# Performance work log

Hardware: AMD Instinct MI355X
Metric: run time of the kernel (lower is better)

The kernel has to match this reference:

```python
import math
import jax
import jax.numpy as jnp
from jax import lax

D_MODEL = 1024
BATCH = 32
SEQ = 256
DEPTH = 2
DEC_BATCH = 4
DEC_SEQ = 1024
PAST_LEN = 256

GRID_W = 64
N_ATTN = 4
DH_ATTN = 64
W_ATTN = N_ATTN * 2 * DH_ATTN
N_FOUR = 4
DG_FOUR = 128
W_FOUR = N_FOUR * DG_FOUR
N_MLSTM = 4
DH_MLSTM = 128
W_MLSTM = N_MLSTM * DH_MLSTM
N_GATE = 4 * N_MLSTM
P_IN = 3 * W_ATTN + W_FOUR + 4 * W_MLSTM + N_GATE
SPLIT_AT = (W_ATTN, 2 * W_ATTN, 3 * W_ATTN, 3 * W_ATTN + W_FOUR,
            3 * W_ATTN + W_FOUR + W_MLSTM, 3 * W_ATTN + W_FOUR + 2 * W_MLSTM,
            3 * W_ATTN + W_FOUR + 3 * W_MLSTM, 3 * W_ATTN + W_FOUR + 4 * W_MLSTM)
N_BRANCH = 3
D_FF = 2816
N_MOD = 9
CHUNK = 64
Q_BLOCK = 128
ROPE_BASE = 10000.0
ROPE_AXIS_PAIRS = DH_ATTN // 4
ATTN_SCALE = DH_ATTN ** -0.5
MLSTM_K_SCALE = DH_MLSTM ** -0.5
EPS = 1e-6


def rms_norm(x, g):
    xf = x.astype(jnp.float32)
    y = xf * lax.rsqrt(jnp.mean(xf * xf, axis=-1, keepdims=True) + EPS)
    return (y * g.astype(jnp.float32)).astype(x.dtype)


def modulate(x, shift, scale):
    return x * (1 + scale[:, None, :]) + shift[:, None, :]


def adaln(cvec, w, b):
    m = jax.nn.silu(cvec) @ w + b
    return jnp.split(m, N_MOD, axis=-1)


def swiglu(u, w_in, w_out):
    a, g = jnp.split(u @ w_in, 2, axis=-1)
    return (jax.nn.silu(a) * g) @ w_out


def grid_rope(n_tok):
    rows = n_tok // GRID_W
    row = jnp.repeat(jnp.arange(rows, dtype=jnp.float32), GRID_W)
    col = (jnp.arange(n_tok) % GRID_W).astype(jnp.float32)
    inv = ROPE_BASE ** (-jnp.arange(ROPE_AXIS_PAIRS, dtype=jnp.float32) / ROPE_AXIS_PAIRS)
    ang = jnp.concatenate([row[:, None] * inv, col[:, None] * inv], axis=-1)
    return jnp.cos(ang), jnp.sin(ang)


def apply_rope(x, cos, sin):
    B, H, T, _ = x.shape
    xm = x.reshape(B, H, T, 2, DH_ATTN)
    c = cos[:, None, :].astype(x.dtype)
    s = sin[:, None, :].astype(x.dtype)
    half = DH_ATTN // 2
    x1, x2 = xm[..., :half], xm[..., half:]
    out = jnp.concatenate([x1 * c - x2 * s, x1 * s + x2 * c], axis=-1)
    return out.reshape(B, H, T, 2 * DH_ATTN)


def diff_lambda(lam_p, lam_init):
    lp = lam_p.astype(jnp.float32)
    return jnp.exp(jnp.sum(lp[0] * lp[1])) - jnp.exp(jnp.sum(lp[2] * lp[3])) + lam_init


def diff_attention(q, k, v, lam, lam_init, g_sub):
    B, H, Tq, _ = q.shape
    nb = Tq // Q_BLOCK
    k1, k2 = k[..., :DH_ATTN], k[..., DH_ATTN:]

    def block(qb):
        s1 = jnp.einsum('bhqd,bhkd->bhqk', qb[..., :DH_ATTN], k1).astype(jnp.float32) * ATTN_SCALE
        s2 = jnp.einsum('bhqd,bhkd->bhqk', qb[..., DH_ATTN:], k2).astype(jnp.float32) * ATTN_SCALE
        p = jax.nn.softmax(s1, axis=-1) - lam * jax.nn.softmax(s2, axis=-1)
        return jnp.einsum('bhqk,bhkd->bhqd', p.astype(v.dtype), v)

    qs = jnp.moveaxis(q.reshape(B, H, nb, Q_BLOCK, 2 * DH_ATTN), 2, 0)
    o = lax.map(block, qs)
    o = jnp.moveaxis(o, 0, 2).reshape(B, H, Tq, 2 * DH_ATTN)
    return rms_norm(o, g_sub) * (1.0 - lam_init)


def fourier_mix(z):
    B, T, _ = z.shape
    zg = z.reshape(B, T, N_FOUR, DG_FOUR).astype(jnp.float32)
    f = jnp.fft.fft2(zg, axes=(1, 3), norm='ortho').real
    return f.reshape(B, T, W_FOUR).astype(z.dtype)


def mlstm_scan(q, k, v, ig, lf, C0, n0, m0):
    B, H, T, D = q.shape
    nc = T // CHUNK

    def chunks(a):
        return jnp.moveaxis(a.reshape((B, H, nc, CHUNK) + a.shape[3:]), 2, 0)

    lower = jnp.tril(jnp.ones((CHUNK, CHUNK), dtype=bool))

    def step(carry, xs):
        C, n, m = carry
        qc, kc, vc, ic, fc = xs
        b = jnp.cumsum(fc, axis=-1)
        logw = jnp.where(lower, b[..., :, None] - b[..., None, :] + ic[..., None, :], -jnp.inf)
        prev = b + m[..., None]
        m_t = jnp.maximum(prev, jnp.max(logw, axis=-1))
        w = jnp.exp(logw - m_t[..., None])
        sp = jnp.exp(prev - m_t)
        s = jnp.einsum('bhtd,bhsd->bhts', qc, kc) * w
        num = sp[..., None] * jnp.einsum('bhvk,bhtk->bhtv', C, qc) + jnp.einsum('bhts,bhsv->bhtv', s, vc)
        den = sp * jnp.einsum('bhk,bhtk->bht', n, qc) + jnp.sum(s, axis=-1)
        h = num / jnp.maximum(jnp.abs(den), jnp.exp(-m_t))[..., None]
        m_new = m_t[..., -1]
        wl = jnp.exp(b[..., -1:] - b + ic - m_new[..., None])
        decay = jnp.exp(b[..., -1] + m - m_new)
        C_new = decay[..., None, None] * C + jnp.einsum('bhs,bhsv,bhsk->bhvk', wl, vc, kc)
        n_new = decay[..., None] * n + jnp.einsum('bhs,bhsk->bhk', wl, kc)
        return (C_new, n_new, m_new), h

    (C1, n1, m1), hs = lax.scan(step, (C0, n0, m0),
                                (chunks(q), chunks(k), chunks(v), chunks(ig), chunks(lf)))
    return jnp.moveaxis(hs, 0, 2).reshape(B, H, T, D), (C1, n1, m1)


def mlstm_bidirectional(q, k, v, ig_f, lf_f, ig_b, lf_b, C0, n0, m0):
    h_f, (Cf, nf, mf) = mlstm_scan(q, k, v, ig_f, lf_f, C0[:, 0], n0[:, 0], m0[:, 0])

    def rev(a):
        return jnp.flip(a, axis=2)

    h_b, (Cb, nb, mb) = mlstm_scan(rev(q), rev(k), rev(v), rev(ig_b), rev(lf_b),
                                   C0[:, 1], n0[:, 1], m0[:, 1])
    return h_f + rev(h_b), (jnp.stack([Cf, Cb], axis=1), jnp.stack([nf, nb], axis=1),
                            jnp.stack([mf, mb], axis=1))


def token_mixer(u, lp, lam_init, ctx):
    B, T, _ = u.shape
    z = u @ lp['w_in']
    za_q, za_k, za_v, zf, zm_q, zm_k, zm_v, zm_o, zg = jnp.split(z, SPLIT_AT, axis=-1)

    def attn_heads(a):
        return a.reshape(B, T, N_ATTN, 2 * DH_ATTN).transpose(0, 2, 1, 3)

    q, k, v = attn_heads(za_q), attn_heads(za_k), attn_heads(za_v)
    if ctx is None:
        q_use, k_use, v_use = q, k, v
    else:
        k_ctx, v_ctx, C0, n0, m0 = ctx
        cos, sin = grid_rope(T)
        q_use = apply_rope(q, cos, sin)
        k_use = jnp.concatenate([k_ctx.astype(k.dtype), apply_rope(k, cos, sin)], axis=2)
        v_use = jnp.concatenate([v_ctx.astype(v.dtype), v], axis=2)
    lam = diff_lambda(lp['attn_lambda'], lam_init)
    a_out = diff_attention(q_use, k_use, v_use, lam, lam_init, lp['g_attn_sub'])
    a_out = a_out.transpose(0, 2, 1, 3).reshape(B, T, W_ATTN)

    f_out = fourier_mix(zf)

    def mlstm_heads(a):
        return a.reshape(B, T, N_MLSTM, DH_MLSTM).transpose(0, 2, 1, 3).astype(jnp.float32)

    mq, mk, mv = mlstm_heads(zm_q), mlstm_heads(zm_k) * MLSTM_K_SCALE, mlstm_heads(zm_v)
    gates = (zg + lp['b_mgate']).astype(jnp.float32).reshape(B, T, 4, N_MLSTM).transpose(2, 0, 3, 1)
    ig_f, lf_f = gates[0], jax.nn.log_sigmoid(gates[1])
    ig_b, lf_b = gates[2], jax.nn.log_sigmoid(gates[3])
    if ctx is None:
        C0 = jnp.zeros((B, 2, N_MLSTM, DH_MLSTM, DH_MLSTM), jnp.float32)
        n0 = jnp.zeros((B, 2, N_MLSTM, DH_MLSTM), jnp.float32)
        m0 = jnp.zeros((B, 2, N_MLSTM), jnp.float32)
    h, (C1, n1, m1) = mlstm_bidirectional(mq, mk, mv, ig_f, lf_f, ig_b, lf_b,
                                          C0.astype(jnp.float32), n0.astype(jnp.float32),
                                          m0.astype(jnp.float32))
    h = rms_norm(h, lp['g_mlstm']).transpose(0, 2, 1, 3).reshape(B, T, W_MLSTM).astype(u.dtype)
    m_out = h * jax.nn.sigmoid(zm_o)

    gb = jax.nn.sigmoid(u @ lp['w_branch_gate']).reshape(B, T, N_BRANCH, D_MODEL)
    merged = (gb[:, :, 0] * (a_out @ lp['w_br_attn'])
              + gb[:, :, 1] * (f_out @ lp['w_br_four'])
              + gb[:, :, 2] * (m_out @ lp['w_br_mlstm']))
    out = merged @ lp['w_out']
    if ctx is None:
        dt = u.dtype
        return out, (k, v, C1.astype(dt), n1.astype(dt), m1.astype(dt))
    return out, None


def trunk_layer(x, mods, lp, lam_init, ctx):
    sh1, sc1, gt1, sh2, sc2, gt2, sh3, sc3, gt3 = mods
    g = lp['g_norm']
    u = modulate(rms_norm(x, g[0]), sh1, sc1)
    x = x + 0.5 * gt1[:, None, :] * swiglu(u, lp['w_ffn1_in'], lp['w_ffn1_out'])
    u = modulate(rms_norm(x, g[1]), sh2, sc2)
    y, ctx_out = token_mixer(u, lp, lam_init, ctx)
    x = x + gt2[:, None, :] * y
    u = modulate(rms_norm(x, g[2]), sh3, sc3)
    x = x + 0.5 * gt3[:, None, :] * swiglu(u, lp['w_ffn2_in'], lp['w_ffn2_out'])
    return x, ctx_out


def setup_inputs(seed: int = 0) -> dict:
    key = jax.random.key(seed)
    ks = jax.random.split(key, 32)
    D = D_MODEL

    def nrm(k, shape, scale):
        return scale * jax.random.normal(k, shape, jnp.float32)

    is_forget = jnp.array([False, True, False, True])
    b_in_gate = nrm(ks[16], (DEPTH, 4, N_MLSTM), 0.1)
    b_fg_gate = 3.0 + 3.0 * jax.random.uniform(ks[17], (DEPTH, 4, N_MLSTM), jnp.float32)
    b_mgate = jnp.where(is_forget[None, :, None], b_fg_gate, b_in_gate).reshape(DEPTH, N_GATE)
    return {
        'x_prompt': nrm(ks[0], (BATCH, SEQ, D), 1.0),
        'x_sample': nrm(ks[1], (DEC_BATCH, DEC_SEQ, D), 1.0),
        'cache_k': nrm(ks[2], (DEC_BATCH, DEPTH, N_ATTN, PAST_LEN, 2 * DH_ATTN), 1.0),
        'cache_v': nrm(ks[3], (DEC_BATCH, DEPTH, N_ATTN, PAST_LEN, 2 * DH_ATTN), 1.0),
        'state_C': nrm(ks[4], (DEC_BATCH, DEPTH, 2, N_MLSTM, DH_MLSTM, DH_MLSTM), 0.3),
        'state_n': nrm(ks[5], (DEC_BATCH, DEPTH, 2, N_MLSTM, DH_MLSTM), 0.3),
        'state_m': nrm(ks[6], (DEC_BATCH, DEPTH, 2, N_MLSTM), 1.0),
        'c': nrm(ks[7], (DEC_BATCH, D), 1.0),
        'c_ctx': nrm(ks[8], (D,), 1.0),
        'w_ada': nrm(ks[9], (DEPTH, D, N_MOD * D), 0.5 * D ** -0.5),
        'b_ada': nrm(ks[10], (DEPTH, N_MOD * D), 0.02),
        'g_norm': 1.0 + nrm(ks[11], (DEPTH, 3, D), 0.02),
        'w_ffn1_in': nrm(ks[12], (DEPTH, D, 2 * D_FF), D ** -0.5),
        'w_ffn1_out': nrm(ks[13], (DEPTH, D_FF, D), D_FF ** -0.5),
        'w_ffn2_in': nrm(ks[14], (DEPTH, D, 2 * D_FF), D ** -0.5),
        'w_ffn2_out': nrm(ks[15], (DEPTH, D_FF, D), D_FF ** -0.5),
        'w_in': nrm(ks[18], (DEPTH, D, P_IN), D ** -0.5),
        'b_mgate': b_mgate,
        'attn_lambda': nrm(ks[19], (DEPTH, 4, DH_ATTN), 0.1),
        'g_attn_sub': 1.0 + nrm(ks[20], (DEPTH, 2 * DH_ATTN), 0.02),
        'g_mlstm': 1.0 + nrm(ks[21], (DEPTH, DH_MLSTM), 0.02),
        'w_branch_gate': nrm(ks[22], (DEPTH, D, N_BRANCH * D), D ** -0.5),
        'w_br_attn': nrm(ks[23], (DEPTH, W_ATTN, D), W_ATTN ** -0.5),
        'w_br_four': nrm(ks[24], (DEPTH, W_FOUR, D), W_FOUR ** -0.5),
# ... rest of the reference not shown
```

## Files before the change

### kernel.hip

```cpp
#include <hip/hip_runtime.h>
#include <hip/hip_cooperative_groups.h>
#include <cstdio>
namespace cg = cooperative_groups;

typedef unsigned short u16;
typedef short bf16x8 __attribute__((ext_vector_type(8)));
typedef short bf16x4 __attribute__((ext_vector_type(4)));
typedef float f32x4 __attribute__((ext_vector_type(4)));
#define LAS __attribute__((address_space(3)))

constexpr int D = 1024, NTOK = 12288, NCTX = 8192, DFF = 2816, PIN = 4112, NBIG = 7936, ZLD = 3584, GBLD = 3072;
constexpr int LDS_BYTES = 131072;
#ifndef PROBE
#define PROBE 0
#endif
constexpr float EPS = 1e-6f;
constexpr size_t O_Y = 0, O_CK = 12582912, O_CV = 20971520, O_SC = 29360128, O_SN = 37748736, O_SM = 37814272;

struct Params {
  const float *x_prompt, *x_sample, *cache_k, *cache_v, *state_C, *state_n, *state_m, *c, *c_ctx, *w_ada, *b_ada, *g_norm,
      *w_ffn1_in, *w_ffn1_out, *w_ffn2_in, *w_ffn2_out, *w_in, *b_mgate, *attn_lambda, *g_attn_sub, *g_mlstm, *w_branch_gate,
      *w_br_attn, *w_br_four, *w_br_mlstm, *w_out, *g_final;
  float* out;
  u16 *wt_ffn1_in, *wt_ffn1_out, *wt_ffn2_in, *wt_ffn2_out, *wt_big, *wt_br, *wt_out;
  u16 *u, *zA, *gb, *Yt, *brin, *hdir, *cs1024, *cs256;
  float *mods, *gate, *rope, *lam, *part;
  unsigned* ctr;
};

typedef float f32x2_ __attribute__((ext_vector_type(2)));
typedef __bf16 bf16v2_ __attribute__((ext_vector_type(2)));
__device__ __forceinline__ unsigned cvt_pk_bf16(float lo, float hi) { f32x2_ v = {lo, hi}; bf16v2_ r = __builtin_convertvector(v, bf16v2_); return __builtin_bit_cast(unsigned, r); }
__device__ __forceinline__ u16 f2bf(float f) { return (u16)cvt_pk_bf16(f, 0.f); }
typedef unsigned u32x4 __attribute__((ext_vector_type(4)));
typedef unsigned u32x2 __attribute__((ext_vector_type(2)));
__device__ __forceinline__ float bf2f(u16 h) { return __uint_as_float(((unsigned)h) << 16); }
__device__ __forceinline__ int tid_opaque() { int t = threadIdx.x; asm volatile("" : "+v"(t)); return t; }
__device__ __forceinline__ float sigmoidf_(float x) { return __builtin_amdgcn_rcpf(1.f + __builtin_amdgcn_exp2f(-1.4426950408889634f * x)); }
__device__ __forceinline__ int cond_of(int row) { return row < NCTX ? 0 : 1 + ((row - NCTX) >> 10); }
__device__ __forceinline__ float lam_init_of(int l) { return l == 0 ? 0.2f : (0.8f - 0.6f * 0.74081822068f); }


#define XB_TMO      128
#define XB_XCNT(j)  (256  + 64 * (j))
#define XB_XSUB(j)  (1280 + 64 * (j))
#define XB_XGEN(j)  (2304 + 64 * (j))
#define XB_TOP      3328
#define XB_TOPGEN   3392
#define XCD_BAR_WORDS 3456
#define XB_CTR      3520
#define XB_PCNT     3584
#define BAR_TOTAL_WORDS 4096
#define XB_SPIN_CAP (1u << 18)
__device__ __forceinline__ unsigned xb_ld(unsigned* p)              { return __hip_atomic_load(p, __ATOMIC_RELAXED, __HIP_MEMORY_SCOPE_AGENT); }
__device__ __forceinline__ unsigned xb_add(unsigned* p, unsigned v) { return __hip_atomic_fetch_add(p, v, __ATOMIC_RELAXED, __HIP_MEMORY_SCOPE_AGENT); }
__device__ __forceinline__ unsigned xb_xcc_id() { return (unsigned)__builtin_amdgcn_s_getreg((3 << 11) | 20) & 0xFu; }
#define XB_SPIN(cond, bar) do { unsigned _sp = 0; while (cond) { __builtin_amdgcn_s_sleep(1); \
    if ((++_sp & 255u) == 0u) { if (xb_ld(&(bar)[XB_TMO])) break; if (_sp > XB_SPIN_CAP) { atomicAdd(&(bar)[XB_TMO], 1u); break; } } } } while (0)
struct XcdBarrier { unsigned* bar; unsigned x; volatile LAS unsigned* st; };
__device__ __forceinline__ XcdBarrier xcd_barrier_post(unsigned* bar, volatile LAS unsigned* st) {
  XcdBarrier b; b.bar = bar; b.x = xb_xcc_id(); b.st = st;
  if (threadIdx.x == 0) (void)xb_add(&bar[XB_XCNT(b.x)], 1u);
  return b;
}
__device__ __forceinline__ void xcd_barrier_complete(unsigned* bar, unsigned x, unsigned& nloc, unsigned& nx) {
  const unsigned G = gridDim.x * gridDim.y * gridDim.z;
  unsigned sum, cnt, mine, sp = 0u;
  for (;;) {
    sum = 0u; cnt = 0u; mine = 0u;
#pragma unroll
    for (unsigned j = 0; j < 16; ++j) { const unsigned c = xb_ld(&bar[XB_XCNT(j)]); sum += c; cnt += (c > 0u) ? 1u : 0u; mine = (j == x) ? c : mine; }
    if (sum == G) break;
    __builtin_amdgcn_s_sleep(1);
    if ((++sp & 255u) == 0u) { if (xb_ld(&bar[XB_TMO])) break; if (sp > XB_SPIN_CAP) { atomicAdd(&bar[XB_TMO], 1u); break; } }
  }
  nloc = mine > 0u ? mine : 1u; nx = cnt > 0u ? cnt : 1u;
}
__device__ __forceinline__ void xcd_barrier(const XcdBarrier& b) {
  asm volatile("s_waitcnt vmcnt(0)" ::: "memory");
  __syncthreads();
  if (threadIdx.x == 0) {
    unsigned* bar = b.bar;
    __builtin_amdgcn_s_waitcnt(0);
    unsigned nloc = b.st[0], nx = b.st[1];
    if (nloc == 0u) { xcd_barrier_complete(bar, b.x, nloc, nx); b.st[0] = nloc; b.st[1] = nx; }
    const unsigned old = xb_add(&bar[XB_XSUB(b.x)], 1u);
    const unsigned gen = old / nloc;
    if (old + 1u == (gen + 1u) * nloc) {
      __builtin_amdgcn_fence(__ATOMIC_RELEASE, "agent");
      asm volatile("s_waitcnt vmcnt(0)" ::: "memory");
      const unsigned og = xb_add(&bar[XB_TOP], 1u);
      const unsigned tg = og / nx;
      if (og + 1u == (tg + 1u) * nx) xb_add(&bar[XB_TOPGEN], 1u);
      else XB_SPIN(xb_ld(&bar[XB_TOPGEN]) == tg, bar);
      __builtin_amdgcn_fence(__ATOMIC_ACQUIRE, "agent");
      xb_add(&bar[XB_XGEN(b.x)], 1u);
      asm volatile("s_waitcnt vmcnt(0)" ::: "memory");
    } else {
      XB_SPIN(xb_ld(&bar[XB_XGEN(b.x)]) == gen, bar);
      __builtin_amdgcn_fence(__ATOMIC_ACQUIRE, "agent");
      asm volatile("s_waitcnt vmcnt(0)" ::: "memory");
    }
  }
  __syncthreads();
}

constexpr int BM = 256, BK = 64, HALF = 128, HTB = HALF * BK * 2;
__device__ __forceinline__ int lds_byte(int r, int c) { const int st = (r >> 4) * 2 + (c >> 5), rr = r & 15, cc = c & 31, ob = rr * 64 + cc * 2; return st * 1024 + (ob ^ (((ob >> 9) & 1) << 5)); }
__device__ __forceinline__ void stage_rc(int b, int& R, int& C) { const int st = b / 1024, sb = b % 1024, swz = sb ^ (((sb >> 9) & 1) << 5); R = (st >> 1) * 16 + swz / 64; C = (st & 1) * 32 + (swz % 64) / 2; }
__device__ __forceinline__ int perm32(int rho) { const int n = rho >> 4, i = rho & 15; return 8 * (i >> 2) + 4 * n + (i & 3); }

struct GUnit { const char* A; const char* B; int pm, pn, aux; };

__device__ __forceinline__ bool tile_order(int L, int nM, int nN, int& pm, int& pn) {
  const int nwg = nM * nN; if (L >= nwg) return false;
  int wgid = L; { const int q = nwg / 8, r = nwg % 8, xcd = wgid % 8, off = wgid / 8; wgid = (xcd < r ? xcd * (q + 1) : r * (q + 1) + (xcd - r) * q) + off; }
  const int nig = 8 * nN, gid = wgid / nig, fm = gid * 8, gsz = (nM - fm) < 8 ? (nM - fm) : 8;
  pm = fm + ((wgid % nig) % gsz); pn = (wgid % nig) / gsz; return true;
}

template <class Sched, class Epi>
__device__ __forceinline__ void gemm_phase(LAS unsigned char* lds, const int lda, const int ldb, const int K, const Sched& S, const Epi& E) {
  const int tid = tid_opaque(), wid = __builtin_amdgcn_readfirstlane(tid >> 6), lane = tid & 63, wr = wid >> 2, wc = wid & 3, fr = lane & 15, fq = lane >> 4;
  const int nt = K / BK;
  unsigned voffA[2], voffB[2];
#pragma unroll
  for (int i = 0; i < 2; ++i) { int R, C; stage_rc(tid * 16 + i * 8192, R, C); const int Rb = (R & ~31) + perm32(R & 31);
    voffA[i] = (unsigned)(R * lda + C) * 2u; voffB[i] = (unsigned)(Rb * ldb + C) * 2u; }
  const size_t kstep = (size_t)(BK * 2);
  const size_t hstepA = (size_t)HALF * lda * 2, hstepB = (size_t)HALF * ldb * 2;
  const unsigned ldsw = (unsigned)wid * 1024u;
  const int aoff = lds_byte(wr * 64 + fr, fq * 8), boff = lds_byte(wc * 32 + fr, fq * 8);
#define PG8_SA(b, h) (((b) * 2 + (h)) * HTB)
#define PG8_SB(b, h) ((4 + (b) * 2 + (h)) * HTB)
#define PG8_STAGE(bufoff, gbase, voff) do { _Pragma("unroll") for (int _i = 0; _i < 2; ++_i) \
// ... 164 lines not shown
    __syncthreads();
    if (tid == 0) {
      __hip_atomic_fetch_add(cnt + un.pm, 1u, __ATOMIC_RELAXED, __HIP_MEMORY_SCOPE_AGENT);
      unsigned sp = 0;
      while (__hip_atomic_load(cnt + un.pm, __ATOMIC_RELAXED, __HIP_MEMORY_SCOPE_AGENT) < 4u) { __builtin_amdgcn_s_sleep(1); if (++sp > (1u << 22)) break; }
    }
    __syncthreads();
    if (tid < 256) { float t = 0.f;
#pragma unroll
      for (int q = 0; q < 4; ++q) t += __hip_atomic_load(slot + q * 256 + tid, __ATOMIC_RELAXED, __HIP_MEMORY_SCOPE_AGENT);
      rs[tid] = rsqrtf(t * (1.f / 1024.f) + EPS); }
    __syncthreads();
    const float* md = mdn + cond * 9216 + col0; const float* gnp = gn + col0;
    f32x4 gw[2][2], sh[2][2];
#pragma unroll
    for (int bj = 0; bj < 2; ++bj)
#pragma unroll
      for (int n = 0; n < 2; ++n) { gw[bj][n] = *(const f32x4*)(gnp + bj * HALF + n * 4);
        if (!fin) { gw[bj][n] *= (1.f + *(const f32x4*)(md + 1024 + bj * HALF + n * 4)); sh[bj][n] = *(const f32x4*)(md + bj * HALF + n * 4); } }
#pragma unroll
    for (int ai = 0; ai < 2; ++ai)
#pragma unroll
      for (int m = 0; m < 4; ++m) { const int rl = ai * HALF + wr * 64 + m * 16 + fr; const float rstd = rs[rl]; const unsigned eo = (unsigned)((un.pm * BM + rl) * D + col0);
#pragma unroll
        for (int bj = 0; bj < 2; ++bj) {
          if (fin) { *(f32x4*)(x + (eo + bj * HALF)) = acc[ai][bj][m][0] * rstd * gw[bj][0]; *(f32x4*)(x + (eo + bj * HALF + 4)) = acc[ai][bj][m][1] * rstd * gw[bj][1]; }
          else *(bf16x8*)(u + (eo + bj * HALF)) = pack8(acc[ai][bj][m][0] * rstd * gw[bj][0] + sh[bj][0], acc[ai][bj][m][1] * rstd * gw[bj][1] + sh[bj][1]); } }
  }
};
struct EpiBig {
  static constexpr bool AFTER_DRAIN = false;
  u16 *zA, *gb, *Yt; float* out; int l; float* gate; const float* bmg;
  __device__ __forceinline__ void operator()(const f32x4 (&acc)[2][2][4][2], const GUnit& u, int wr, int wc, int fr, int fq) const {
    const int row0 = u.pm * BM + wr * 64 + fr; const int pn = u.pn; const int colw = wc * 32 + fq * 8;
#pragma unroll
    for (int ai = 0; ai < 2; ++ai)
#pragma unroll
      for (int m = 0; m < 4; ++m) {
        const int row = row0 + ai * HALF + m * 16;
#pragma unroll
        for (int bj = 0; bj < 2; ++bj) {
          const int c = pn * BM + bj * HALF + colw;
          f32x4 v0 = acc[ai][bj][m][0], v1 = acc[ai][bj][m][1];
          if (pn < 6) {
            *(bf16x8*)(zA + (size_t)row * ZLD + c) = pack8(v0, v1);
            if (pn >= 2 && row < NCTX) {
              const int cc = (c - 512) & 511, hh = cc >> 7, d = cc & 127, b = row >> 8, t = row & 255;
              float* o = out + (pn < 4 ? O_CK : O_CV) + ((((size_t)(b * 2 + l) * 4 + hh) * 256 + t) * 128 + d);
              *(f32x4*)o = v0; *(f32x4*)(o + 4) = v1;
            }
          } else if (pn < 10) {
            const int cp = c - 1536, g = cp >> 8, j = cp & 255, cs = j >> 7, np = j & 127;
            u16* base;
            if (row < NCTX) { const int b = row >> 8, t = row & 255; base = Yt + (size_t)b * 512 * 512 + (size_t)(g * 128 + np) * 512 + cs * 256 + t;
#pragma unroll
              for (int q = 0; q < 4; ++q) { base[(size_t)q * 512] = f2bf(v0[q]); base[(size_t)(q + 4) * 512] = f2bf(v1[q]); }
            } else { const int rr = row - NCTX, b = rr >> 10, t = rr & 1023; base = Yt + (size_t)32 * 512 * 512 + (size_t)b * 512 * 2048 + (size_t)(g * 128 + np) * 2048 + cs * 1024 + t;
#pragma unroll
              for (int q = 0; q < 4; ++q) { base[(size_t)q * 2048] = f2bf(v0[q]); base[(size_t)(q + 4) * 2048] = f2bf(v1[q]); }
            }
          } else if (pn < 18) {
            if (pn == 12 || pn == 13) { v0 *= 0.08838834764831845f; v1 *= 0.08838834764831845f; }
            if (pn >= 16) {
#pragma unroll
              for (int q = 0; q < 4; ++q) { v0[q] = sigmoidf_(v0[q]); v1[q] = sigmoidf_(v1[q]); }
            }
            *(bf16x8*)(zA + (size_t)row * ZLD + (c - 1024)) = pack8(v0, v1);
          } else if (pn < 30) {
#pragma unroll
            for (int q = 0; q < 4; ++q) { v0[q] = sigmoidf_(v0[q]); v1[q] = sigmoidf_(v1[q]); }
            *(bf16x8*)(gb + (size_t)row * GBLD + (c - 4608)) = pack8(v0, v1);
          } else if (bj == 0 && wc == 0 && fq < 2) {
#pragma unroll
            for (int q = 0; q < 8; ++q) { const int j = fq * 8 + q; float a = (q < 4 ? v0[q] : v1[q - 4]) + bmg[l * 16 + j];
              if ((j >> 2) & 1) a = fminf(a, 0.f) - log1pf(__expf(-fabsf(a)));
              gate[(size_t)row * 16 + j] = a; }
          }
        }
      }
  }
};
struct EpiBranch {
  static constexpr bool AFTER_DRAIN = false;
  float* tmp; const u16* gb; u16* merged;
  __device__ __forceinline__ void operator()(const f32x4 (&acc)[2][2][4][2], const GUnit& u, int wr, int wc, int fr, int fq) const {
    const int row0 = u.pm * BM + wr * 64 + fr, col0 = u.pn * BM + wc * 32 + fq * 8; const int br = u.aux;
#pragma unroll
    for (int ai = 0; ai < 2; ++ai)
#pragma unroll
      for (int mp = 0; mp < 2; ++mp) {
        bf16x8 g8[2][2]; f32x4 tv[2][2][2];
#pragma unroll
        for (int mm = 0; mm < 2; ++mm)
#pragma unroll
          for (int bj = 0; bj < 2; ++bj) { const int row = row0 + ai * HALF + (mp * 2 + mm) * 16, c = col0 + bj * HALF;
            g8[mm][bj] = *(const bf16x8*)(gb + (size_t)row * GBLD + br * D + c);
            if (br > 0) { const float* tp = tmp + (size_t)row * D + c; tv[mm][bj][0] = *(const f32x4*)tp; tv[mm][bj][1] = *(const f32x4*)(tp + 4); } }
#pragma unroll
        for (int mm = 0; mm < 2; ++mm)
#pragma unroll
          for (int bj = 0; bj < 2; ++bj) { const int row = row0 + ai * HALF + (mp * 2 + mm) * 16, c = col0 + bj * HALF; const int m = mp * 2 + mm;
            f32x4 r0, r1;
#pragma unroll
            for (int q = 0; q < 4; ++q) { r0[q] = bf2f((u16)g8[mm][bj][q]) * acc[ai][bj][m][0][q]; r1[q] = bf2f((u16)g8[mm][bj][q + 4]) * acc[ai][bj][m][1][q]; }
            if (br > 0) { r0 += tv[mm][bj][0]; r1 += tv[mm][bj][1]; }
            float* tp = tmp + (size_t)row * D + c;
            if (br < 2) { *(f32x4*)tp = r0; *(f32x4*)(tp + 4) = r1; }
            else *(bf16x8*)(merged + (size_t)row * D + c) = pack8(r0, r1); }
      }
  }
};
struct EpiFour {
  static constexpr bool AFTER_DRAIN = false;
  u16* fo; float scale;
  __device__ __forceinline__ void operator()(const f32x4 (&acc)[2][2][4][2], const GUnit& u, int wr, int wc, int fr, int fq) const {
    const int row0 = u.pm + wr * 64 + fr, col0 = u.pn * BM + wc * 32 + fq * 8;
#pragma unroll
    for (int ai = 0; ai < 2; ++ai)
#pragma unroll
      for (int m = 0; m < 4; ++m)
#pragma unroll
        for (int bj = 0; bj < 2; ++bj)
          *(bf16x8*)(fo + (size_t)(row0 + ai * HALF + m * 16) * 512 + col0 + bj * HALF) = pack8(acc[ai][bj][m][0] * scale, acc[ai][bj][m][1] * scale);
  }
};

struct TrJob { const float* src; u16* dst; int lds_, ldd, k0, ns0, nd0, mode; };
__device__ __forceinline__ void tr_decode(const Params& p, int l, int j, TrJob& t) {
  t.mode = 0;
  if (j < 352 || (j >= 528 && j < 880)) { const bool second = j >= 528; const int q = second ? j - 528 : j; const int kt = q / 22, nb = q % 22;
    t.src = (second ? p.w_ffn2_in : p.w_ffn1_in) + (size_t)l * D * 2 * DFF; t.dst = second ? p.wt_ffn2_in : p.wt_ffn1_in; t.lds_ = 2 * DFF; t.ldd = D; t.k0 = kt * 64; t.ns0 = nb * 256; t.nd0 = 0; t.mode = 1; }
  else if (j < 528 || (j >= 880 && j < 1056)) { const bool second = j >= 880; const int q = second ? j - 880 : j - 352; const int kt = q >> 2, nb = q & 3;
    t.src = (second ? p.w_ffn2_out : p.w_ffn1_out) + (size_t)l * DFF * D; t.dst = second ? p.wt_ffn2_out : p.wt_ffn1_out; t.lds_ = D; t.ldd = DFF; t.k0 = kt * 64; t.ns0 = nb * 256; t.nd0 = t.ns0; }
  else if (j < 1280) { const int q = j - 1056, kt = q / 14, nb = q % 14; t.src = p.w_in + (size_t)l * D * PIN; t.dst = p.wt_big; t.lds_ = PIN; t.ldd = D; t.k0 = kt * 64;
    if (nb < 6) { t.ns0 = nb * 256; t.nd0 = t.ns0; } else { t.ns0 = 2048 + (nb - 6) * 256; t.nd0 = t.ns0 + 512; } }
  else if (j < 1472) { const int q = j - 1280, kt = q / 12, nb = q % 12; t.src = p.w_branch_gate + (size_t)l * D * 3 * D; t.dst = p.wt_big; t.lds_ = 3 * D; t.ldd = D; t.k0 = kt * 64; t.ns0 = nb * 256; t.nd0 = 4608 + t.ns0; }
  else if (j < 1568) { const int q = j - 1472, br = q >> 5, jj = q & 31, kt = jj >> 2, nb = jj & 3;
    t.src = (br == 0 ? p.w_br_attn : br == 1 ? p.w_br_four : p.w_br_mlstm) + (size_t)l * 512 * D; t.dst = p.wt_br + (size_t)br * D * 512; t.lds_ = D; t.ldd = 512; t.k0 = kt * 64; t.ns0 = nb * 256; t.nd0 = t.ns0; }
  else { const int q = j - 1568, kt = q >> 2, nb = q & 3; t.src = p.w_out + (size_t)l * D * D; t.dst = p.wt_out; t.lds_ = D; t.ldd = D; t.k0 = kt * 64; t.ns0 = nb * 256; t.nd0 = t.ns0; }
}
__device__ __forceinline__ void tr_load(const TrJob& t, int tid, f32x4 (&r)[8]) {
#pragma unroll
  for (int i = 0; i < 8; ++i) { const int idx = tid + i * 512, kk = idx >> 6, c4 = idx & 63; r[i] = *(const f32x4*)(t.src + (size_t)(t.k0 + kk) * t.lds_ + t.ns0 + c4 * 4); }
}

__device__ void wf_job(const Params& p, int l, int job, LAS float* sm) {
  const int tid = tid_opaque();
  const int g = job >> 5, kb = (job >> 1) & 15, jh = job & 1; LAS float* W = sm; LAS float* ct = sm + 64 * 129;
  __syncthreads();
  for (int i = tid; i < 64 * 32; i += 512) { const int kk = i >> 5, c4 = i & 31;
    const float4 v = *(const float4*)(p.w_in + ((size_t)l * D + kb * 64 + kk) * PIN + 1536 + g * 128 + c4 * 4);
    LAS float* s = W + kk * 129 + c4 * 4; s[0] = v.x; s[1] = v.y; s[2] = v.z; s[3] = v.w; }
  if (tid < 128) ct[tid] = cospif((float)tid / 64.f);
  __syncthreads();
  const int kk = tid & 63, jg = tid >> 6; float a[16];
#pragma unroll
  for (int q = 0; q < 16; ++q) a[q] = 0.f;
  const int jbase = jh * 128 + jg * 16;
  for (int c = 0; c < 128; ++c) { const float w = W[kk * 129 + c];
#pragma unroll
    for (int q = 0; q < 16; ++q) { const int j = jbase + q; const int idx = jh ? ((c * (j - 128) - 32) & 127) : ((c * j) & 127); a[q] += w * ct[idx]; } }
#pragma unroll
  for (int q = 0; q < 16; ++q) p.wt_big[(size_t)(1536 + g * 256 + jbase + q) * D + kb * 64 + kk] = f2bf(a[q]);
}

__device__ void mods_job(const Params& p, int job, LAS float* sm) {
  const int tid = tid_opaque();
  const int l = job / 72, cb = job % 72; LAS float* sc = sm; LAS float* part = sm + 5 * 1024;
  __syncthreads();
  for (int i = tid; i < 5 * 1024; i += 512) { const int ci = i >> 10, k = i & 1023; const float v = ci == 0 ? p.c_ctx[k] : p.c[(ci - 1) * D + k]; sc[i] = v * sigmoidf_(v); }
  __syncthreads();
  const int cg4 = tid & 31, kp = tid >> 5; f32x4 a[5];
#pragma unroll
  for (int ci = 0; ci < 5; ++ci) a[ci] = (f32x4){0.f, 0.f, 0.f, 0.f};
  const float* wp = p.w_ada + ((size_t)l * D + kp * 64) * 9216 + cb * 128 + cg4 * 4;
#pragma unroll 8
  for (int k = 0; k < 64; ++k) { const f32x4 w = *(const f32x4*)(wp + (size_t)k * 9216);
#pragma unroll
    for (int ci = 0; ci < 5; ++ci) a[ci] += sc[ci * 1024 + kp * 64 + k] * w; }
#pragma unroll
  for (int ci = 0; ci < 5; ++ci)
#pragma unroll
    for (int q = 0; q < 4; ++q) part[(kp * 5 + ci) * 128 + cg4 * 4 + q] = a[ci][q];
  __syncthreads();
  for (int o = tid; o < 640; o += 512) { const int ci = o >> 7, cc = o & 127; float s = p.b_ada[(size_t)l * 9216 + cb * 128 + cc];
    for (int q = 0; q < 16; ++q) s += part[(q * 5 + ci) * 128 + cc];
    p.mods[((size_t)l * 5 + ci) * 9216 + cb * 128 + cc] = s; }
}

__device__ void prep_seg(const Params& p, int l, int seg, LAS unsigned char* lds, volatile LAS int* segdone) {
  if (segdone[l * 2 + seg]) return;
// ... 248 lines not shown
  const size_t sidx = ((size_t)(b * 2 + l) * 2 + dir) * 4 + h;
  f32x4 accC[8];
  __syncthreads();
  if (lat) { const float* cp = p.state_C + sidx * 16384 + (size_t)(wid * 16 + fr) * 128 + fq * 4;
#pragma unroll
    for (int kt = 0; kt < 8; ++kt) accC[kt] = *(const f32x4*)(cp + kt * 16);
    if (tid < 128) nvec[tid] = p.state_n[sidx * 128 + tid];
  } else {
#pragma unroll
    for (int kt = 0; kt < 8; ++kt) accC[kt] = (f32x4){0.f, 0.f, 0.f, 0.f};
    if (tid < 128) nvec[tid] = 0.f;
  }
#pragma unroll
  for (int kt = 0; kt < 8; ++kt) *(LAS bf16x4*)(Cs + (wid * 16 + fr) * 272 + (kt * 16 + fq * 4) * 2) = pack4(accC[kt][0], accC[kt][1], accC[kt][2], accC[kt][3]);
  float mst = lat ? p.state_m[sidx] : 0.f;
  f32x4 qraw[2], kraw[2], vraw[2]; float igr = 0.f, lfr = 0.f;
#define ML_ISSUE(ch_) do { const int ch__ = (ch_); { const int pos = tid >> 3, c16 = (tid & 7) * 16; const int gp_ = ch__ * 64 + pos, tok = dir ? T - 1 - gp_ : gp_; \
      const u16* zp = p.zA + (size_t)(seqbase + tok) * ZLD + h * 128 + c16; \
      qraw[0] = *(const f32x4*)(zp + 1536); qraw[1] = *(const f32x4*)(zp + 1536 + 8); kraw[0] = *(const f32x4*)(zp + 2048); kraw[1] = *(const f32x4*)(zp + 2048 + 8); } \
    { const int gp_ = ch__ * 64 + lane, tok = dir ? T - 1 - gp_ : gp_; const u16* vp = p.zA + (size_t)(seqbase + tok) * ZLD + 2560 + h * 128 + wid * 16; \
      vraw[0] = *(const f32x4*)vp; vraw[1] = *(const f32x4*)(vp + 8); \
      if (wid == 0) { const float* gp = p.gate + (size_t)(seqbase + tok) * 16 + dir * 8 + h; igr = gp[0]; lfr = gp[4]; } } } while (0)
  ML_ISSUE(0);
  for (int ch = 0; ch < nch; ++ch) {
    if (wid == 0) {
      const float ig = igr, lf = lfr; float bs = lf;
#pragma unroll
      for (int o = 1; o < 64; o <<= 1) { const float t = __shfl_up(bs, o); if (lane >= o) bs += t; }
      const float a = ig - bs; float gm = a;
#pragma unroll
      for (int o = 1; o < 64; o <<= 1) { const float t = __shfl_up(gm, o); if (lane >= o) gm = fmaxf(gm, t); }
      gm = fmaxf(gm, mst);
      const float g63 = __shfl(gm, 63), b63 = __shfl(bs, 63);
      a_s[lane] = a; g_s[lane] = gm; sp_s[lane] = __expf(mst - gm); wl_s[lane] = __expf(a - g63); em_s[lane] = __expf(-(bs + gm));
      if (lane == 0) { scal[0] = __expf(mst - g63); scal[1] = b63 + g63; } }
    { const int pos = tid >> 3, c16 = (tid & 7) * 16;
      *(LAS f32x4*)(Qs + pos * 272 + c16 * 2) = qraw[0]; *(LAS f32x4*)(Qs + pos * 272 + c16 * 2 + 16) = qraw[1];
      *(LAS f32x4*)(Ks + pos * 272 + c16 * 2) = kraw[0]; *(LAS f32x4*)(Ks + pos * 272 + c16 * 2 + 16) = kraw[1]; }
    { const bf16x8 v0 = __builtin_bit_cast(bf16x8, vraw[0]), v1 = __builtin_bit_cast(bf16x8, vraw[1]);
#pragma unroll
      for (int i = 0; i < 8; ++i) { *(LAS u16*)(VTs + (wid * 16 + i) * 144 + lane * 2) = (u16)v0[i]; *(LAS u16*)(VTs + (wid * 16 + 8 + i) * 144 + lane * 2) = (u16)v1[i]; } }
    if (ch + 1 < nch) ML_ISSUE(ch + 1);
    __syncthreads();
    { const float wl = wl_s[lane]; const bf16x8 k0 = *(const LAS bf16x8*)(Ks + lane * 272 + wid * 32), k1 = *(const LAS bf16x8*)(Ks + lane * 272 + wid * 32 + 16);
#pragma unroll
      for (int i = 0; i < 8; ++i) { *(LAS u16*)(KTs + (wid * 16 + i) * 144 + lane * 2) = f2bf(bf2f((u16)k0[i]) * wl); *(LAS u16*)(KTs + (wid * 16 + 8 + i) * 144 + lane * 2) = f2bf(bf2f((u16)k1[i]) * wl); } }
    { const int tt = wid & 3, spq = wid >> 2; const int t = tt * 16 + fr; const float gt = g_s[t]; float dsum = 0.f;
      bf16x8 Qf[4];
#pragma unroll
      for (int kk = 0; kk < 4; ++kk) Qf[kk] = *(const LAS bf16x8*)(Qs + t * 272 + (kk * 32 + fq * 8) * 2);
#pragma unroll
      for (int s2 = 0; s2 < 2; ++s2) { const int st = spq * 2 + s2; f32x4 acc = (f32x4){0.f, 0.f, 0.f, 0.f};
        if (st <= tt) {
#pragma unroll
          for (int kk = 0; kk < 4; ++kk) { const bf16x8 Kf = *(const LAS bf16x8*)(Ks + (st * 16 + fr) * 272 + (kk * 32 + fq * 8) * 2); acc = __builtin_amdgcn_mfma_f32_16x16x32_bf16(Kf, Qf[kk], acc, 0, 0, 0); }
        }
        float vv[4];
#pragma unroll
        for (int j = 0; j < 4; ++j) { const int s = st * 16 + fq * 4 + j; const float w = (s <= t) ? __expf(a_s[s] - gt) : 0.f; vv[j] = acc[j] * w; dsum += vv[j]; }
        *(LAS bf16x4*)(Ss + t * 144 + (st * 16 + fq * 4) * 2) = pack4(vv[0], vv[1], vv[2], vv[3]); }
      dsum += __shfl_xor(dsum, 16); dsum += __shfl_xor(dsum, 32);
      if (fq == 0) denp[spq * 64 + t] = dsum; }
    { const int t = tid >> 3, part = tid & 7; const bf16x8 q0 = *(const LAS bf16x8*)(Qs + t * 272 + part * 32), q1 = *(const LAS bf16x8*)(Qs + t * 272 + part * 32 + 16); float s = 0.f;
#pragma unroll
      for (int i = 0; i < 8; ++i) s += nvec[part * 16 + i] * bf2f((u16)q0[i]) + nvec[part * 16 + 8 + i] * bf2f((u16)q1[i]);
      s += __shfl_xor(s, 1); s += __shfl_xor(s, 2); s += __shfl_xor(s, 4);
      if (part == 0) nq_s[t] = s; }
    __syncthreads();
    const float decay = scal[0];
    { const int tt = wid & 3, vh = wid >> 2; const int t = tt * 16 + fr; const float spt = sp_s[t]; const float den = spt * nq_s[t] + denp[t] + denp[64 + t];
      const float rdn = 1.f / fmaxf(fabsf(den), em_s[t]);
      bf16x8 Qf[4], Sf[2];
#pragma unroll
      for (int kk = 0; kk < 4; ++kk) Qf[kk] = *(const LAS bf16x8*)(Qs + t * 272 + (kk * 32 + fq * 8) * 2);
#pragma unroll
      for (int ks = 0; ks < 2; ++ks) Sf[ks] = *(const LAS bf16x8*)(Ss + t * 144 + (ks * 32 + fq * 8) * 2);
      const int gp_ = ch * 64 + t, tok = dir ? T - 1 - gp_ : gp_; u16* hp = p.hdir + ((size_t)dir * NTOK + seqbase + tok) * 512 + h * 128 + fq * 4;
#pragma unroll
      for (int v4 = 0; v4 < 4; ++v4) { const int vt = vh * 4 + v4; f32x4 aS = (f32x4){0.f, 0.f, 0.f, 0.f}, aI = (f32x4){0.f, 0.f, 0.f, 0.f};
#pragma unroll
        for (int kk = 0; kk < 4; ++kk) { const bf16x8 Cf = *(const LAS bf16x8*)(Cs + (vt * 16 + fr) * 272 + (kk * 32 + fq * 8) * 2); aS = __builtin_amdgcn_mfma_f32_16x16x32_bf16(Cf, Qf[kk], aS, 0, 0, 0); }
#pragma unroll
        for (int ks = 0; ks < 2; ++ks) { const bf16x8 Vf = *(const LAS bf16x8*)(VTs + (vt * 16 + fr) * 144 + (ks * 32 + fq * 8) * 2); aI = __builtin_amdgcn_mfma_f32_16x16x32_bf16(Vf, Sf[ks], aI, 0, 0, 0); }
        *(bf16x4*)(hp + vt * 16) = pack4((spt * aS[0] + aI[0]) * rdn, (spt * aS[1] + aI[1]) * rdn, (spt * aS[2] + aI[2]) * rdn, (spt * aS[3] + aI[3]) * rdn); } }
    float nsum = 0.f;
    { bf16x8 Vf[2];
#pragma unroll
      for (int ks = 0; ks < 2; ++ks) Vf[ks] = *(const LAS bf16x8*)(VTs + (wid * 16 + fr) * 144 + (ks * 32 + fq * 8) * 2);
#pragma unroll
      for (int kt = 0; kt < 8; ++kt) { accC[kt] *= decay;
#pragma unroll
        for (int ks = 0; ks < 2; ++ks) { const bf16x8 Kf = *(const LAS bf16x8*)(KTs + (kt * 16 + fr) * 144 + (ks * 32 + fq * 8) * 2); accC[kt] = __builtin_amdgcn_mfma_f32_16x16x32_bf16(Kf, Vf[ks], accC[kt], 0, 0, 0); } }
      if (tid < 128) {
#pragma unroll
        for (int q = 0; q < 8; ++q) { const bf16x8 kv = *(const LAS bf16x8*)(KTs + tid * 144 + q * 16);
#pragma unroll
          for (int i = 0; i < 8; ++i) nsum += bf2f((u16)kv[i]); } } }
    mst = scal[1];
    __syncthreads();
#pragma unroll
    for (int kt = 0; kt < 8; ++kt) *(LAS bf16x4*)(Cs + (wid * 16 + fr) * 272 + (kt * 16 + fq * 4) * 2) = pack4(accC[kt][0], accC[kt][1], accC[kt][2], accC[kt][3]);
    if (tid < 128) nvec[tid] = decay * nvec[tid] + nsum;
  }
#undef ML_ISSUE
  if (!lat) {
    float* cpb = p.out + O_SC + sidx * 16384; const unsigned coff = (unsigned)((wid * 16 + fr) * 128 + fq * 4);
#pragma unroll
    for (int kt = 0; kt < 8; ++kt) *(f32x4*)(cpb + (coff + kt * 16)) = accC[kt];
    __syncthreads();
    if (tid < 128) p.out[O_SN + sidx * 128 + tid] = nvec[tid];
    if (tid == 0) p.out[O_SM + sidx] = mst;
  }
}

__device__ void mixers_phase(const Params& p, int ci, int l, LAS unsigned char* lds, int mask = 7) {
  __shared__ int s_item;
  const int tid = tid_opaque();
  for (;;) {
    __syncthreads();
    if (tid == 0) s_item = (int)atomicAdd(p.ctr + XB_CTR + ci, 1u);
    __syncthreads();
    const int item = s_item;
    if (item >= 768) break;
    const int ty = (item < 32 || (item >= 192 && item < 256)) ? 4 : ((item < 64 || (item >= 256 && item < 512)) ? 1 : 2);
    if (!(mask & ty)) continue;
    if (ty == 4) {
      OneSched S; int ld; float scale;
      if (item < 32) { const int b = item >> 3, mt = (item >> 1) & 3, nt = item & 1; ld = 2048; scale = 1.f / sqrtf(1024.f * 128.f);
        S.u.A = (const char*)(p.cs1024 + (size_t)mt * 256 * 2048); S.u.B = (const char*)(p.Yt + (size_t)32 * 512 * 512 + (size_t)b * 512 * 2048 + (size_t)nt * 256 * 2048);
        S.u.pm = NCTX + b * 1024 + mt * 256; S.u.pn = nt; S.u.aux = 0; }
      else { const int i2 = item - 192, b = i2 >> 1, nt = i2 & 1; ld = 512; scale = 1.f / sqrtf(256.f * 128.f);
        S.u.A = (const char*)p.cs256; S.u.B = (const char*)(p.Yt + (size_t)b * 512 * 512 + (size_t)nt * 256 * 512);
        S.u.pm = b * 256; S.u.pn = nt; S.u.aux = 0; }
      EpiFour E{p.brin + (size_t)NTOK * 512, scale};
      gemm_phase(lds, ld, ld, ld, S, E);
    } else if (ty == 1) mlstm_item(p, l, item < 64 ? item - 32 : 32 + (item - 256), lds);
    else attn_item(p, l, item < 192 ? item - 64 : 128 + (item - 512), lds);
  }
}

__device__ void mpost_phase(const Params& p, int l) {
  const int tid = tid_opaque(), wid = tid >> 6, lane = tid & 63;
  for (int row = blockIdx.x * 8 + wid; row < NTOK; row += gridDim.x * 8) {
    const bf16x8 hf = *(const bf16x8*)(p.hdir + (size_t)row * 512 + lane * 8), hb = *(const bf16x8*)(p.hdir + ((size_t)NTOK + row) * 512 + lane * 8);
    const bf16x8 mo = *(const bf16x8*)(p.zA + (size_t)row * ZLD + 3072 + lane * 8);
    float s[8], ss = 0.f;
#pragma unroll
    for (int i = 0; i < 8; ++i) { s[i] = bf2f((u16)hf[i]) + bf2f((u16)hb[i]); ss += s[i] * s[i]; }
    ss += __shfl_xor(ss, 1); ss += __shfl_xor(ss, 2); ss += __shfl_xor(ss, 4); ss += __shfl_xor(ss, 8);
    const float rstd = rsqrtf(ss * (1.f / 128.f) + EPS); const float* g = p.g_mlstm + l * 128 + (lane & 15) * 8; bf16x8 o;
#pragma unroll
    for (int i = 0; i < 8; ++i) o[i] = (short)f2bf(s[i] * rstd * g[i] * bf2f((u16)mo[i]));
    *(bf16x8*)(p.brin + ((size_t)2 * NTOK + row) * 512 + lane * 8) = o;
  }
}

__global__ void __launch_bounds__(512) fwd_megakernel(Params p_) {
  const Params& p = *(const Params*)(const __attribute__((address_space(4))) void*)__builtin_amdgcn_kernarg_segment_ptr();
  extern __shared__ __attribute__((aligned(16))) unsigned char shm_[];
  LAS unsigned char* lds = (LAS unsigned char*)shm_;
  cg::grid_group grid = cg::this_grid();
  const int G = gridDim.x, c = blockIdx.x;
  __shared__ uint4 xb_words; __shared__ int s_segdone[4];
  if (threadIdx.x == 0) xb_words = make_uint4(0u, 0u, 0u, 0u);
  if (threadIdx.x < 4) s_segdone[threadIdx.x] = 0;
  __syncthreads();
  const XcdBarrier xb = xcd_barrier_post(p.ctr, (volatile LAS unsigned*)&xb_words);
#define GSYNC() xcd_barrier(xb)
  if (p.out == nullptr) grid.sync();
  for (int ph = 0; ph < 25; ++ph) {
    const int l = ph == 0 ? 0 : (ph - 1) / 12, kind = ph == 0 ? -1 : (ph - 1) - l * 12;
    if (kind == 3 || kind == 9 || (kind == 0 && l == 1)) continue;
    const float* md = p.mods + (size_t)l * 5 * 9216;
    int hl = -1, hs = 0;
    if (kind == -1) { phase0(p, lds); hl = 0; hs = 0; }
    else if (kind == 0) norm_phase(p, 0, 0, lds);
    else if (kind == 1 || kind == 10) {
      TileSched S{p.u, kind == 1 ? p.wt_ffn1_in : p.wt_ffn2_in, D, D, 48, 22, G, c}; EpiSwiglu E{p.zA}; gemm_phase(lds, D, D, D, S, E);
      if (kind == 1) { hl = l; hs = 1; } else if (l == 0) { hl = 1; hs = 0; }
    } else if (kind == 2 || kind == 11 || kind == 8) {
      const bool isout = kind == 8; const int Kd = isout ? D : DFF;
      TileSched S{isout ? p.hdir : p.zA, isout ? p.wt_out : (kind == 2 ? p.wt_ffn1_out : p.wt_ffn2_out), Kd, Kd, 48, 4, G, c};
      EpiResidNorm E{p, l, kind};
      gemm_phase(lds, Kd, Kd, Kd, S, E);
      if (kind == 2) { hl = l; hs = 1; } else if (l == 0) { hl = 1; hs = 0; }
    } else if (kind == 4) { TileSched S{p.u, p.wt_big, D, D, 48, 31, G, c}; EpiBig E{p.zA, p.gb, p.Yt, p.out, l, p.gate, p.b_mgate}; gemm_phase(lds, D, D, D, S, E); }
    else if (kind == 5) mixers_phase(p, l, l, lds);
    else if (kind == 6) mpost_phase(p, l);
    else { BranchSched S{p.brin, p.wt_br, G, c}; EpiBranch E{(float*)p.zA, p.gb, p.hdir}; gemm_phase(lds, 512, 512, 512, S, E); if (l == 0) { hl = 1; hs = 0; } }
    if (hl >= 0) prep_seg(p, hl, hs, lds, (volatile LAS int*)s_segdone);
    GSYNC();
  }
}


extern "C" void kernel_launch(void* const* d_in, const int* in_sizes, int n_in, void* d_out, int out_size, void* d_ws, size_t ws_size, hipStream_t stream) {
  static int grid_blocks = 0;
  if (!grid_blocks) {
    int dev = 0, cus = 0, per_cu = 0;
    hipGetDevice(&dev);
    hipDeviceGetAttribute(&cus, hipDeviceAttributeMultiprocessorCount, dev);
    hipFuncSetAttribute((const void*)fwd_megakernel, hipFuncAttributeMaxDynamicSharedMemorySize, LDS_BYTES);
    hipOccupancyMaxActiveBlocksPerMultiprocessor(&per_cu, (const void*)fwd_megakernel, 512, LDS_BYTES);
    if (per_cu < 1) per_cu = 1;
    grid_blocks = cus * 1;
    (void)hipGetLastError();
  }
  Params p{};
  const float** ip = (const float**)&p;
  for (int i = 0; i < 27; ++i) ip[i] = (const float*)d_in[i];
  p.out = (float*)d_out;
  char* w = (char*)d_ws; size_t off = 0;
  auto take = [&](size_t bytes) { char* r = w + off; off += (bytes + 255) & ~(size_t)255; return r; };
  p.wt_ffn1_in = (u16*)take((size_t)2 * DFF * D * 2); p.wt_ffn1_out = (u16*)take((size_t)D * DFF * 2);
  p.wt_ffn2_in = (u16*)take((size_t)2 * DFF * D * 2); p.wt_ffn2_out = (u16*)take((size_t)D * DFF * 2);
  p.wt_big = (u16*)take((size_t)NBIG * D * 2); p.wt_br = (u16*)take((size_t)3 * D * 512 * 2); p.wt_out = (u16*)take((size_t)D * D * 2);
  p.u = (u16*)take((size_t)NTOK * D * 2);
  p.zA = (u16*)take((size_t)NTOK * ZLD * 2); p.gb = (u16*)take((size_t)NTOK * GBLD * 2);
  p.Yt = (u16*)take((size_t)NTOK * 1024 * 2); p.brin = (u16*)take((size_t)3 * NTOK * 512 * 2); p.hdir = (u16*)take((size_t)2 * NTOK * 512 * 2);
  p.cs1024 = (u16*)take((size_t)1024 * 2048 * 2); p.cs256 = (u16*)take((size_t)256 * 512 * 2);
  p.mods = (float*)take((size_t)2 * 5 * 9216 * 4); p.gate = (float*)take((size_t)NTOK * 16 * 4); p.rope = (float*)take((size_t)1024 * 32 * 2 * 4);
  p.lam = (float*)take(256); p.part = (float*)take((size_t)6 * 48 * 4 * 256 * 4); p.ctr = (unsigned*)take(BAR_TOTAL_WORDS * 4);
  if (off > ws_size) { fprintf(stderr, "kernel_launch: workspace too small: need %zu have %zu\n", off, ws_size); return; }
  if (hipMemsetAsync(p.ctr, 0, BAR_TOTAL_WORDS * 4, stream) != hipSuccess) { fprintf(stderr, "memset failed\n"); return; }
  void* args[] = {&p};
  hipError_t e = hipLaunchCooperativeKernel((const void*)fwd_megakernel, dim3(grid_blocks), dim3(512), args, LDS_BYTES, stream);
  if (e != hipSuccess) fprintf(stderr, "cooperative launch failed: %s (grid %d)\n", hipGetErrorString(e), grid_blocks);
}
```

Before: 2.128 ms.

## Fuse mLSTM post-processing into mixers phase and store branch accumulator as bf16

Removes the separate mLSTM post-processing phase and its grid barrier. The second of the two direction blocks for each (layer, sequence, head), detected with an atomic counter, sums the forward and backward outputs, applies RMSNorm, the g_mlstm scale and the output gate, and writes the branch input. Direction outputs are now written and read with agent-scope atomics so the other block sees them. The branch-GEMM epilogue also keeps its running partial sum in bf16 instead of fp32, halving that traffic at some cost in precision.

```diff
diff --git a/kernel.hip b/kernel.hip
--- a/kernel.hip
+++ b/kernel.hip
@@ -50,7 +50,8 @@
 #define XCD_BAR_WORDS 3456
 #define XB_CTR      3520
 #define XB_PCNT     3584
-#define BAR_TOTAL_WORDS 4096
+#define XB_MCNT     3904
+#define BAR_TOTAL_WORDS 4352
 #define XB_SPIN_CAP (1u << 18)
 __device__ __forceinline__ unsigned xb_ld(unsigned* p)              { return __hip_atomic_load(p, __ATOMIC_RELAXED, __HIP_MEMORY_SCOPE_AGENT); }
 __device__ __forceinline__ unsigned xb_add(unsigned* p, unsigned v) { return __hip_atomic_fetch_add(p, v, __ATOMIC_RELAXED, __HIP_MEMORY_SCOPE_AGENT); }
@@ -381,20 +382,21 @@
 };
 struct EpiBranch {
   static constexpr bool AFTER_DRAIN = false;
-  float* tmp; const u16* gb; u16* merged;
+  u16* tmp; const u16* gb; u16* merged;
   __device__ __forceinline__ void operator()(const f32x4 (&acc)[2][2][4][2], const GUnit& u, int wr, int wc, int fr, int fq) const {
     const int row0 = u.pm * BM + wr * 64 + fr, col0 = u.pn * BM + wc * 32 + fq * 8; const int br = u.aux;
+    u16* dst = br < 2 ? tmp : merged;
 #pragma unroll
     for (int ai = 0; ai < 2; ++ai)
 #pragma unroll
       for (int mp = 0; mp < 2; ++mp) {
-        bf16x8 g8[2][2]; f32x4 tv[2][2][2];
+        bf16x8 g8[2][2], t8[2][2];
 #pragma unroll
         for (int mm = 0; mm < 2; ++mm)
 #pragma unroll
           for (int bj = 0; bj < 2; ++bj) { const int row = row0 + ai * HALF + (mp * 2 + mm) * 16, c = col0 + bj * HALF;
             g8[mm][bj] = *(const bf16x8*)(gb + (size_t)row * GBLD + br * D + c);
-            if (br > 0) { const float* tp = tmp + (size_t)row * D + c; tv[mm][bj][0] = *(const f32x4*)tp; tv[mm][bj][1] = *(const f32x4*)(tp + 4); } }
+            if (br > 0) t8[mm][bj] = *(const bf16x8*)(tmp + (size_t)row * D + c); }
 #pragma unroll
         for (int mm = 0; mm < 2; ++mm)
 #pragma unroll
@@ -402,10 +404,10 @@
             f32x4 r0, r1;
 #pragma unroll
             for (int q = 0; q < 4; ++q) { r0[q] = bf2f((u16)g8[mm][bj][q]) * acc[ai][bj][m][0][q]; r1[q] = bf2f((u16)g8[mm][bj][q + 4]) * acc[ai][bj][m][1][q]; }
-            if (br > 0) { r0 += tv[mm][bj][0]; r1 += tv[mm][bj][1]; }
-            float* tp = tmp + (size_t)row * D + c;
-            if (br < 2) { *(f32x4*)tp = r0; *(f32x4*)(tp + 4) = r1; }
-            else *(bf16x8*)(merged + (size_t)row * D + c) = pack8(r0, r1); }
+            if (br > 0) {
+#pragma unroll
+              for (int q = 0; q < 4; ++q) { r0[q] += bf2f((u16)t8[mm][bj][q]); r1[q] += bf2f((u16)t8[mm][bj][q + 4]); } }
+            *(bf16x8*)(dst + (size_t)row * D + c) = pack8(r0, r1); }
       }
   }
 };
@@ -820,7 +822,8 @@
         for (int kk = 0; kk < 4; ++kk) { const bf16x8 Cf = *(const LAS bf16x8*)(Cs + (vt * 16 + fr) * 272 + (kk * 32 + fq * 8) * 2); aS = __builtin_amdgcn_mfma_f32_16x16x32_bf16(Cf, Qf[kk], aS, 0, 0, 0); }
 #pragma unroll
         for (int ks = 0; ks < 2; ++ks) { const bf16x8 Vf = *(const LAS bf16x8*)(VTs + (vt * 16 + fr) * 144 + (ks * 32 + fq * 8) * 2); aI = __builtin_amdgcn_mfma_f32_16x16x32_bf16(Vf, Sf[ks], aI, 0, 0, 0); }
-        *(bf16x4*)(hp + vt * 16) = pack4((spt * aS[0] + aI[0]) * rdn, (spt * aS[1] + aI[1]) * rdn, (spt * aS[2] + aI[2]) * rdn, (spt * aS[3] + aI[3]) * rdn); } }
+        const bf16x4 hv = pack4((spt * aS[0] + aI[0]) * rdn, (spt * aS[1] + aI[1]) * rdn, (spt * aS[2] + aI[2]) * rdn, (spt * aS[3] + aI[3]) * rdn);
+        __hip_atomic_store((unsigned long long*)(hp + vt * 16), __builtin_bit_cast(unsigned long long, hv), __ATOMIC_RELAXED, __HIP_MEMORY_SCOPE_AGENT); } }
     float nsum = 0.f;
     { bf16x8 Vf[2];
 #pragma unroll
@@ -848,6 +851,33 @@
     __syncthreads();
     if (tid < 128) p.out[O_SN + sidx * 128 + tid] = nvec[tid];
     if (tid == 0) p.out[O_SM + sidx] = mst;
+  }
+  asm volatile("s_waitcnt vmcnt(0)" ::: "memory");
+  __syncthreads();
+  LAS unsigned* flag = (LAS unsigned*)(fl + 644);
+  if (tid == 0) *flag = __hip_atomic_fetch_add(p.ctr + XB_MCNT + l * 144 + (lat ? 32 + b : b) * 4 + h, 1u, __ATOMIC_RELAXED, __HIP_MEMORY_SCOPE_AGENT);
+  __syncthreads();
+  if (*flag == 1u) {
+    const int rsub = tid >> 4, cq = tid & 15; const float* g = p.g_mlstm + l * 128 + cq * 8;
+    for (int r0 = 0; r0 < T; r0 += 32) {
+      const size_t row = (size_t)(seqbase + r0 + rsub); const int c = h * 128 + cq * 8;
+      const unsigned long long* pf = (const unsigned long long*)(p.hdir + row * 512 + c); const unsigned long long* pb = (const unsigned long long*)(p.hdir + ((size_t)NTOK + row) * 512 + c);
+      unsigned long long f0 = __hip_atomic_load(pf, __ATOMIC_RELAXED, __HIP_MEMORY_SCOPE_AGENT), f1 = __hip_atomic_load(pf + 1, __ATOMIC_RELAXED, __HIP_MEMORY_SCOPE_AGENT);
+      unsigned long long b0 = __hip_atomic_load(pb, __ATOMIC_RELAXED, __HIP_MEMORY_SCOPE_AGENT), b1 = __hip_atomic_load(pb + 1, __ATOMIC_RELAXED, __HIP_MEMORY_SCOPE_AGENT);
+      const bf16x8 mo = *(const bf16x8*)(p.zA + row * ZLD + 3072 + c);
+      const bf16x4 hf0 = __builtin_bit_cast(bf16x4, f0), hf1 = __builtin_bit_cast(bf16x4, f1), hb0 = __builtin_bit_cast(bf16x4, b0), hb1 = __builtin_bit_cast(bf16x4, b1);
+      float s[8], ss = 0.f;
+#pragma unroll
+      for (int i = 0; i < 4; ++i) { s[i] = bf2f((u16)hf0[i]) + bf2f((u16)hb0[i]); s[i + 4] = bf2f((u16)hf1[i]) + bf2f((u16)hb1[i]); }
+#pragma unroll
+      for (int i = 0; i < 8; ++i) ss += s[i] * s[i];
+      ss += __shfl_xor(ss, 1); ss += __shfl_xor(ss, 2); ss += __shfl_xor(ss, 4); ss += __shfl_xor(ss, 8);
+      const float rstd = rsqrtf(ss * (1.f / 128.f) + EPS);
+      f32x4 o0, o1;
+#pragma unroll
+      for (int i = 0; i < 4; ++i) { o0[i] = s[i] * rstd * g[i] * bf2f((u16)mo[i]); o1[i] = s[i + 4] * rstd * g[i + 4] * bf2f((u16)mo[i + 4]); }
+      *(bf16x8*)(p.brin + ((size_t)2 * NTOK + row) * 512 + c) = pack8(o0, o1);
+    }
   }
 }
 
@@ -908,7 +938,7 @@
   if (p.out == nullptr) grid.sync();
   for (int ph = 0; ph < 25; ++ph) {
     const int l = ph == 0 ? 0 : (ph - 1) / 12, kind = ph == 0 ? -1 : (ph - 1) - l * 12;
-    if (kind == 3 || kind == 9 || (kind == 0 && l == 1)) continue;
+    if (kind == 3 || kind == 9 || kind == 6 || (kind == 0 && l == 1)) continue;
     const float* md = p.mods + (size_t)l * 5 * 9216;
     int hl = -1, hs = 0;
     if (kind == -1) { phase0(p, lds); hl = 0; hs = 0; }
@@ -925,7 +955,7 @@
     } else if (kind == 4) { TileSched S{p.u, p.wt_big, D, D, 48, 31, G, c}; EpiBig E{p.zA, p.gb, p.Yt, p.out, l, p.gate, p.b_mgate}; gemm_phase(lds, D, D, D, S, E); }
     else if (kind == 5) mixers_phase(p, l, l, lds);
     else if (kind == 6) mpost_phase(p, l);
-    else { BranchSched S{p.brin, p.wt_br, G, c}; EpiBranch E{(float*)p.zA, p.gb, p.hdir}; gemm_phase(lds, 512, 512, 512, S, E); if (l == 0) { hl = 1; hs = 0; } }
+    else { BranchSched S{p.brin, p.wt_br, G, c}; EpiBranch E{p.zA, p.gb, p.hdir}; gemm_phase(lds, 512, 512, 512, S, E); if (l == 0) { hl = 1; hs = 0; } }
     if (hl >= 0) prep_seg(p, hl, hs, lds, (volatile LAS int*)s_segdone);
     GSYNC();
   }
```

Result: no change. 2.108 ms (-0.9%).
